# Optimization experiments

Measured on AMD Instinct MI355X. Metric: run time of the kernel, lower is better.

The kernel has to match this reference:

```python
"""Hybrid bidirectional encoder trunk (DEPTH post-norm DeepNorm layers) applied with the same
weights to two request groups.

Inputs : x_prompt (BATCH, SEQ, D_MODEL), x_sample (DEC_BATCH, DEC_SEQ, D_MODEL), per-layer weights
         stacked along a leading DEPTH axis.
Outputs: (y_prompt (BATCH, SEQ, D_MODEL), y_sample (DEC_BATCH, DEC_SEQ, D_MODEL)).

Each layer:
  h   = x @ W_in                       single combined projection, columns split among head groups
  A   = 2-D neighbourhood attention    (4 heads, window min(8,ROWS) x 16, clamped, learned 2-D rel. bias)
  B   = grouped-query attention        (8 q heads / 2 kv heads, RMS-normed q,k, 2-D axial rotary)
  C   = chunked spatial gating (gMLP)  (4 channel groups, u * (W_s LN(v) + b) over 128-token chunks)
  x   = LN1(alpha * x + concat(A,B,C) @ W_out)
  x   = LN2(alpha * x + ExpertChoiceSwiGLU(x))
"""
import jax, jax.numpy as jnp
from jax import lax
import numpy as np

D_MODEL = 1024
BATCH = 4
SEQ = 4096
DEPTH = 4
DEC_BATCH = 16
DEC_SEQ = 4096

GRID_W = 64
HEAD_DIM = D_MODEL // 16
NA_HEADS = 4
NA_KH_MAX = 8
NA_KW = 16
GQA_HEADS = 8
GQA_KV_HEADS = 2
Q_BLOCK = 128
ROPE_THETA = 10000.0
SG_GROUPS = 4
SG_CHUNK = 128
NA_WIDTH = NA_HEADS * HEAD_DIM
GQA_WIDTH = GQA_HEADS * HEAD_DIM
KV_WIDTH = GQA_KV_HEADS * HEAD_DIM
SG_WIDTH = SG_GROUPS * HEAD_DIM
D_MIX = NA_WIDTH + GQA_WIDTH + SG_WIDTH
D_IN = 3 * NA_WIDTH + GQA_WIDTH + 2 * KV_WIDTH + 2 * SG_WIDTH
N_EXPERTS = 16
CAPACITY_FACTOR = 2
D_EXPERT = 2048
LN_EPS = 1e-5
QK_EPS = 1e-6
DN_ALPHA = (2 * DEPTH) ** 0.25
DN_BETA = (8 * DEPTH) ** -0.25


def layer_norm(x, g, b):
    xf = x.astype(jnp.float32)
    mu = jnp.mean(xf, -1, keepdims=True)
    var = jnp.mean(jnp.square(xf - mu), -1, keepdims=True)
    return ((xf - mu) * lax.rsqrt(var + LN_EPS) * g + b).astype(x.dtype)


def rms_norm(x, g):
    xf = x.astype(jnp.float32)
    return (xf * lax.rsqrt(jnp.mean(xf * xf, -1, keepdims=True) + QK_EPS) * g).astype(x.dtype)


def axial_rope_angles(S):
    t = jnp.arange(S)
    row = (t // GRID_W).astype(jnp.float32)
    col = (t % GRID_W).astype(jnp.float32)
    n_freq = HEAD_DIM // 4
    inv = ROPE_THETA ** (-jnp.arange(n_freq, dtype=jnp.float32) / n_freq)
    ang = jnp.concatenate([row[:, None] * inv, col[:, None] * inv], -1)
    return jnp.cos(ang), jnp.sin(ang)


def apply_rope(x, cos, sin):
    xf = x.astype(jnp.float32).reshape(*x.shape[:-1], HEAD_DIM // 2, 2)
    x0, x1 = xf[..., 0], xf[..., 1]
    c = cos[None, :, None, :]
    s = sin[None, :, None, :]
    out = jnp.stack([x0 * c - x1 * s, x0 * s + x1 * c], -1)
    return out.reshape(x.shape).astype(x.dtype)


def neighbourhood_attention(q, k, v, rpb):
    B, S, H, dh = q.shape
    rows = S // GRID_W
    kh = min(NA_KH_MAX, rows)
    qg = q.reshape(B, rows, GRID_W, H, dh)
    kg = k.reshape(B, rows, GRID_W, H, dh)
    vg = v.reshape(B, rows, GRID_W, H, dh)
    col = jnp.arange(GRID_W)
    col_start = jnp.clip(col - NA_KW // 2, 0, GRID_W - NA_KW)
    col_idx = col_start[:, None] + jnp.arange(NA_KW)[None, :]
    dcol = col_idx - col[:, None] + (NA_KW - 1)
    scale = HEAD_DIM ** -0.5

    def row_block(r):
        rs = jnp.clip(r - kh // 2, 0, rows - kh)
        qr = lax.dynamic_index_in_dim(qg, r, axis=1, keepdims=False)
        kb = lax.dynamic_slice_in_dim(kg, rs, kh, axis=1)
        vb = lax.dynamic_slice_in_dim(vg, rs, kh, axis=1)
        kn = kb[:, :, col_idx]
        vn = vb[:, :, col_idx]
        drow = rs + jnp.arange(kh) - r + (NA_KH_MAX - 1)
        bias = rpb[:, drow][:, :, dcol].transpose(0, 2, 1, 3)
        s = jnp.einsum('bwhd,biwjhd->bhwij', qr, kn,
                       preferred_element_type=jnp.float32) * scale + bias[None].astype(jnp.float32)
        p = jax.nn.softmax(s.reshape(B, H, GRID_W, kh * NA_KW), axis=-1)
        p = p.reshape(B, H, GRID_W, kh, NA_KW).astype(vn.dtype)
        return jnp.einsum('bhwij,biwjhd->bwhd', p, vn)

    o = lax.map(row_block, jnp.arange(rows))
    return jnp.moveaxis(o, 0, 1).reshape(B, S, H, dh)


def gqa_attention(q, k, v):
    B, S, H, dh = q.shape
    G = H // GQA_KV_HEADS
    nb = S // Q_BLOCK
    scale = HEAD_DIM ** -0.5
    qb = q.reshape(B, nb, Q_BLOCK, GQA_KV_HEADS, G, dh).transpose(1, 0, 2, 3, 4, 5)

    def block(qi):
        s = jnp.einsum('bqkgd,bskd->bkgqs', qi, k, preferred_element_type=jnp.float32) * scale
        p = jax.nn.softmax(s, axis=-1).astype(v.dtype)
        return jnp.einsum('bkgqs,bskd->bqkgd', p, v)

    o = lax.map(block, qb)
    return o.transpose(1, 0, 2, 3, 4, 5).reshape(B, S, H, dh)


def spatial_gating(u, v, w_s, b_s, g_v, b_v):
    B, S, G, c = v.shape
    vn = layer_norm(v, g_v, b_v)
    nc = S // SG_CHUNK
    vc = vn.reshape(B, nc, SG_CHUNK, G, c)
    mixed = jnp.einsum('gpq,bnqgc->bnpgc', w_s, vc) + b_s.T[None, None, :, :, None]
    return u * mixed.reshape(B, S, G, c)


def token_mixer(x, w_in, rpb, q_norm, k_norm, w_s, b_s, g_v, b_v, w_out, cos, sin):
    B, S, _ = x.shape
    h = x @ w_in
    sizes = (NA_WIDTH, NA_WIDTH, NA_WIDTH, GQA_WIDTH, KV_WIDTH, KV_WIDTH, SG_WIDTH, SG_WIDTH)
    points = [int(p) for p in np.cumsum(sizes)[:-1]]
    qa, ka, va, qb, kb, vb, uc, vc = jnp.split(h, points, axis=-1)

    def heads(t, n):
        return t.reshape(B, S, n, HEAD_DIM)

    ya = neighbourhood_attention(heads(qa, NA_HEADS), heads(ka, NA_HEADS), heads(va, NA_HEADS), rpb)
    qb = apply_rope(rms_norm(heads(qb, GQA_HEADS), q_norm), cos, sin)
    kb = apply_rope(rms_norm(heads(kb, GQA_KV_HEADS), k_norm), cos, sin)
    yb = gqa_attention(qb, kb, heads(vb, GQA_KV_HEADS))
    yc = spatial_gating(jax.nn.gelu(heads(uc, SG_GROUPS)), jax.nn.gelu(heads(vc, SG_GROUPS)),
                        w_s, b_s, g_v, b_v)
    y = jnp.concatenate([ya.reshape(B, S, NA_WIDTH), yb.reshape(B, S, GQA_WIDTH),
                         yc.reshape(B, S, SG_WIDTH)], axis=-1)
    return y @ w_out


def expert_choice_ffn(x, w_router, w_gate, w_up, w_down):
    B, S, D = x.shape
    n = B * S
    cap = CAPACITY_FACTOR * n // N_EXPERTS
    xt = x.reshape(n, D)
    aff = jax.nn.softmax((xt @ w_router).astype(jnp.float32), axis=-1)
    gate, idx = lax.top_k(aff.T, cap)
    xe = xt[idx]
    hid = jax.nn.silu(jnp.einsum('ecd,edf->ecf', xe, w_gate)) * jnp.einsum('ecd,edf->ecf', xe, w_up)
    ye = jnp.einsum('ecf,efd->ecd', hid, w_down) * gate[..., None].astype(x.dtype)
    out = jnp.zeros_like(xt).at[idx.reshape(-1)].add(ye.reshape(-1, D))
    return out.reshape(B, S, D)


def run_trunk(x, ln_in_g, ln_in_b, w_in, na_rpb, q_norm, k_norm, sg_w, sg_b, sg_ln_g, sg_ln_b,
              w_out, ln1_g, ln1_b, w_router, w_gate, w_up, w_down, ln2_g, ln2_b):
    S = x.shape[1]
    cos, sin = axial_rope_angles(S)
    x = layer_norm(x, ln_in_g, ln_in_b)
    for l in range(DEPTH):
        mix = token_mixer(x, w_in[l], na_rpb[l], q_norm[l], k_norm[l], sg_w[l], sg_b[l],
                          sg_ln_g[l], sg_ln_b[l], w_out[l], cos, sin)
        x = layer_norm(DN_ALPHA * x + mix, ln1_g[l], ln1_b[l])
        ffn = expert_choice_ffn(x, w_router[l], w_gate[l], w_up[l], w_down[l])
        x = layer_norm(DN_ALPHA * x + ffn, ln2_g[l], ln2_b[l])
    return x


def setup_inputs(seed: int = 0) -> dict:
    key = jax.random.key(seed)
    ks = jax.random.split(key, 21)
    f32 = jnp.float32

    def nrm(k, shape, scale):
        return jax.random.normal(k, shape, f32) * scale

    def gain(k, shape):
        return 1.0 + 0.02 * jax.random.normal(k, shape, f32)

    return {
        "x_prompt": nrm(ks[0], (BATCH, SEQ, D_MODEL), 1.0),
        "x_sample": nrm(ks[1], (DEC_BATCH, DEC_SEQ, D_MODEL), 1.0),
        "ln_in_g": gain(ks[2], (D_MODEL,)),
        "ln_in_b": nrm(ks[3], (D_MODEL,), 0.02),
        "w_in": nrm(ks[4], (DEPTH, D_MODEL, D_IN), D_MODEL ** -0.5),
        "na_rpb": nrm(ks[5], (DEPTH, NA_HEADS, 2 * NA_KH_MAX - 1, 2 * NA_KW - 1), 0.1),
        "q_norm": gain(ks[6], (DEPTH, HEAD_DIM)),
        "k_norm": gain(ks[7], (DEPTH, HEAD_DIM)),
        "sg_w": nrm(ks[8], (DEPTH, SG_GROUPS, SG_CHUNK, SG_CHUNK), SG_CHUNK ** -0.5),
        "sg_b": gain(ks[9], (DEPTH, SG_GROUPS, SG_CHUNK)),
        "sg_ln_g": gain(ks[10], (DEPTH, SG_GROUPS, HEAD_DIM)),
        "sg_ln_b": nrm(ks[11], (DEPTH, SG_GROUPS, HEAD_DIM), 0.02),
        "w_out": nrm(ks[12], (DEPTH, D_MIX, D_MODEL), DN_BETA * D_MIX ** -0.5),
        "ln1_g": gain(ks[13], (DEPTH, D_MODEL)),
        "ln1_b": nrm(ks[14], (DEPTH, D_MODEL), 0.02),
        "w_router": nrm(ks[15], (DEPTH, D_MODEL, N_EXPERTS), D_MODEL ** -0.5),
        "w_gate": nrm(ks[16], (DEPTH, N_EXPERTS, D_MODEL, D_EXPERT), D_MODEL ** -0.5),
        "w_up": nrm(ks[17], (DEPTH, N_EXPERTS, D_MODEL, D_EXPERT), D_MODEL ** -0.5),
        "w_down": nrm(ks[18], (DEPTH, N_EXPERTS, D_EXPERT, D_MODEL), DN_BETA * D_EXPERT ** -0.5),
        "ln2_g": gain(ks[19], (DEPTH, D_MODEL)),
        "ln2_b": nrm(ks[20], (DEPTH, D_MODEL), 0.02),
    }


def reference(x_prompt, x_sample, ln_in_g, ln_in_b, w_in, na_rpb, q_norm, k_norm, sg_w, sg_b,
              sg_ln_g, sg_ln_b, w_out, ln1_g, ln1_b, w_router, w_gate, w_up, w_down, ln2_g, ln2_b):
    y_prompt = run_trunk(x_prompt, ln_in_g, ln_in_b, w_in, na_rpb, q_norm, k_norm, sg_w, sg_b,
                         sg_ln_g, sg_ln_b, w_out, ln1_g, ln1_b, w_router, w_gate, w_up, w_down,
                         ln2_g, ln2_b)
    y_sample = run_trunk(x_sample, ln_in_g, ln_in_b, w_in, na_rpb, q_norm, k_norm, sg_w, sg_b,
                         sg_ln_g, sg_ln_b, w_out, ln1_g, ln1_b, w_router, w_gate, w_up, w_down,
                         ln2_g, ln2_b)
    return (y_prompt, y_sample)
```

## Files before the change

kernel.hip:

```cpp
#include <hip/hip_runtime.h>
#include <hip/hip_bf16.h>
#include <cstdio>
#include <cstdint>
#ifndef BAL_PROBE
#define BAL_PROBE 0
#endif
#ifndef BAL_PROBE_N
#define BAL_PROBE_N 0
#endif
#ifndef LN1_ROWS
#define LN1_ROWS 4
#endif
#ifndef GQA_MSUM
#define GQA_MSUM false
#endif
namespace pg8 {
#define PG8_LAS __attribute__((address_space(3)))
typedef unsigned short bf16_t;
typedef short bf16x8 __attribute__((ext_vector_type(8)));
typedef float f32x4 __attribute__((ext_vector_type(4)));
typedef unsigned u32x4 __attribute__((ext_vector_type(4)));
typedef int v4i_t __attribute__((ext_vector_type(4)));
typedef int v8i_t __attribute__((ext_vector_type(8)));
constexpr int BM = 256, BK = 64, HALF = 128, HTB = HALF * BK * 2  , STAGE_BYTES = 8 * HTB, NXCD = 8, WGM = 8;
// ... 524 lines not shown
constexpr size_t WS_ROPE = 1 * MiB;
constexpr size_t WS_WSBF = 2 * MiB;
constexpr size_t WS_WIN = 4 * MiB;
constexpr size_t WS_WOUT = 8 * MiB;
constexpr size_t WS_WGU = 16 * MiB;
constexpr size_t WS_WD = 144 * MiB;
constexpr size_t WS_AFF = 208 * MiB;
constexpr size_t WS_SLOTOF = 214 * MiB;
constexpr size_t WS_IDX = 220 * MiB;
constexpr size_t WS_GATE = 221 * MiB;
constexpr size_t WS_STATS = 222 * MiB;
constexpr size_t WS_XB = 224 * MiB;
constexpr size_t WS_H = 384 * MiB;
constexpr size_t WS_SB = 544 * MiB;
constexpr size_t WS_HID = 704 * MiB;
constexpr size_t WS_XB8 = 1344 * MiB;
constexpr size_t WS_VT = 1424 * MiB;
constexpr size_t WS_SET1 = 1468 * MiB;
constexpr size_t WS_DUMMY = 1676 * MiB;
constexpr size_t WS_END = 1676 * MiB;
__device__ __forceinline__ size_t wset(int l) { return (l & 1) ? (WS_SET1 - 2 * MiB) : (size_t)0; }
#ifndef CONV_SPLIT_ITEMS
#define CONV_SPLIT_ITEMS 20480
#endif
constexpr int VTP = SEQ + 64;
constexpr int CW_TMO = 0, CW_BAR = 4096;

constexpr int NWAVES = 8;
constexpr int RING_BYTES = 131072, LDSCTL_OFF = RING_BYTES, MISC_OFF = LDSCTL_OFF + 320, LDS_BYTES = 147456;

__device__ __forceinline__ unsigned f2bf(float f) { unsigned u = __builtin_bit_cast(unsigned, f); return (u + 0x7fffu + ((u >> 16) & 1u)) >> 16; }
__device__ __forceinline__ unsigned pk2(float lo, float hi) { return f2bf(lo) | (f2bf(hi) << 16); }
__device__ __forceinline__ float bf2f(unsigned short b) { return __builtin_bit_cast(float, (unsigned)b << 16); }
template <int O> __device__ __forceinline__ float shx(float v) {
    static_assert(O >= 1 && O < 32, "ds_swizzle bit mode covers xor distances 1..31");
    return __builtin_bit_cast(float, __builtin_amdgcn_ds_swizzle(__builtin_bit_cast(int, v), 0x1f | (O << 10)));
}
__device__ __forceinline__ float sum32(float v) { const auto rr = __builtin_amdgcn_permlane32_swap(__float_as_uint(v), __float_as_uint(v), false, false); return __uint_as_float(rr[0]) + __uint_as_float(rr[1]); }
__device__ __forceinline__ float max32(float v) { const auto rr = __builtin_amdgcn_permlane32_swap(__float_as_uint(v), __float_as_uint(v), false, false); return fmaxf(__uint_as_float(rr[0]), __uint_as_float(rr[1])); }
__device__ __forceinline__ float other32(float v, bool upper) { const auto rr = __builtin_amdgcn_permlane32_swap(__float_as_uint(v), __float_as_uint(v), false, false); return __uint_as_float(upper ? rr[0] : rr[1]); }
__device__ __forceinline__ float wave_sum(float v) {
    v += shx<1>(v); v += shx<2>(v); v += shx<4>(v); v += shx<8>(v); v += shx<16>(v);
    return sum32(v);
}
__device__ __forceinline__ float gelu_tanh(float x) {
    const float u = 0.7978845608028654f * (x + 0.044715f * x * x * x);
    const float e = __builtin_amdgcn_exp2f((2.0f * LOG2E) * u);
    const float th = 1.0f - 2.0f * __builtin_amdgcn_rcpf(e + 1.0f);
    return 0.5f * x * (1.0f + th);
}
__device__ __forceinline__ float clamp8(float v) { return __builtin_amdgcn_fmed3f(v, -440.f, 440.f); }
__device__ __forceinline__ unsigned pk4_fp8(float a, float b, float c, float d) { int w = 0; w = __builtin_amdgcn_cvt_pk_fp8_f32(clamp8(a), clamp8(b), w, false); w = __builtin_amdgcn_cvt_pk_fp8_f32(clamp8(c), clamp8(d), w, true); return (unsigned)w; }
constexpr float WGU_SCALE = 64.f, WD_SCALE = 128.f, HID_SCALE = 8.f, YE_SCALE = 64.f;
__device__ __forceinline__ int crow(int r, int hi) { return (r & 3) + 8 * (r >> 2) + 4 * hi; }
__device__ __forceinline__ s16x4 tr_read(const LAS unsigned char* p) { return __builtin_bit_cast(s16x4, __builtin_amdgcn_ds_read_tr16_b64_v4i16((LAS v4i16_t*)p)); }
#define MFMA32(a, b, c) __builtin_amdgcn_mfma_f32_32x32x16_bf16((a), (b), (c), 0, 0, 0)

using pg8::Unit; using pg8::BM; using pg8::HALF;
__device__ __forceinline__ u32x4 pack8(const f32x4& a, const f32x4& b) { u32x4 w; w.x = pg8::cvt_pk_bf16(a[0], a[1]); w.y = pg8::cvt_pk_bf16(a[2], a[3]); w.z = pg8::cvt_pk_bf16(b[0], b[1]); w.w = pg8::cvt_pk_bf16(b[2], b[3]); return w; }

struct EpiIn {
    static constexpr bool PERM = true, AFTER_DRAIN = false;
    bf16* H; const float* qn; const float* kn; const float* gv; const float* bv; const float* rope; bf16* VT;
    __device__ __forceinline__ void operator()(const f32x4 (&acc)[2][2][4][2], const Unit& u, int wr, int wc, int fr, int fq) const {
        const int pn = u.pn;
        int mode; const float* gain = qn; float osc = 1.f;
        if (pn == 0) { mode = 1; osc = C2; } else if (pn <= 2) mode = 0; else if (pn <= 4) { mode = 2; gain = qn; osc = C2; }
        else if (pn == 5) { if (wc < 2) { mode = 2; gain = kn; osc = 1.f; } else mode = 0; } else if (pn == 6) mode = 3; else mode = 4;
        const int row0 = u.pm * BM + wr * 64 + fr;
        bf16* Hb = H + (size_t)row0 * DIN + pn * 256 + wc * 64 + 8 * fq;
#define EPI_ROWS(BODY) _Pragma("unroll") for (int ai = 0; ai < 2; ++ai) _Pragma("unroll") for (int m = 0; m < 4; ++m) { const int rofs = ai * HALF + m * 16; f32x4 v[2][2]; \
            _Pragma("unroll") for (int bj = 0; bj < 2; ++bj) _Pragma("unroll") for (int n = 0; n < 2; ++n) v[bj][n] = acc[ai][bj][m][n]; \
            BODY \
            bf16* rowp = Hb + (size_t)rofs * DIN; _Pragma("unroll") for (int bj = 0; bj < 2; ++bj) *(u32x4*)(rowp + 32 * bj) = pack8(v[bj][0], v[bj][1]); }
#define EPI_ALL(EXPR) _Pragma("unroll") for (int bj = 0; bj < 2; ++bj) _Pragma("unroll") for (int n = 0; n < 2; ++n) { EXPR }
        if (mode == 5) {
#pragma unroll
            for (int ai = 0; ai < 2; ++ai)
#pragma unroll
                for (int m = 0; m < 4; ++m) { const int t = row0 + ai * HALF + m * 16; bf16* vb = VT + ((size_t)((t >> 12) * 4 + wc) * 64 + 8 * fq) * VTP + (t & (SEQ - 1));
#pragma unroll
                    for (int bj = 0; bj < 2; ++bj)
#pragma unroll
                        for (int n = 0; n < 2; ++n)
#pragma unroll
                            for (int i = 0; i < 4; ++i) vb[(size_t)(32 * bj + 4 * n + i) * VTP] = (bf16)f2bf(acc[ai][bj][m][n][i]); }
        }
        else if (mode == 0) { EPI_ROWS( ; ) }
        else if (mode == 1) { EPI_ROWS( EPI_ALL( v[bj][n] = v[bj][n] * osc; ) ) }
        else if (mode == 2) {
            EPI_ROWS(
                float ss = 0.f;
                EPI_ALL( const f32x4 x = v[bj][n]; ss += (x[0] * x[0] + x[1] * x[1]) + (x[2] * x[2] + x[3] * x[3]); )
                ss += shx<16>(ss); ss = sum32(ss);
                const float rstd = osc * __builtin_amdgcn_rsqf(ss * (1.0f / 64.0f) + QK_EPS);
                const int sp = (row0 + rofs) & (SEQ - 1);
                EPI_ALL(
                    const f32x4 gg = *(const f32x4*)(gain + 32 * bj + 8 * fq + 4 * n);
                    const f32x4 cs = *(const f32x4*)(rope + ((size_t)sp * 32 + 16 * bj + 4 * fq + 2 * n) * 2);
                    const f32x4 x = v[bj][n] * rstd * gg;
                    f32x4 o; o[0] = x[0] * cs[0] - x[1] * cs[1]; o[1] = x[0] * cs[1] + x[1] * cs[0]; o[2] = x[2] * cs[2] - x[3] * cs[3]; o[3] = x[2] * cs[3] + x[3] * cs[2];
                    v[bj][n] = o; )
                asm volatile("" ::: "memory");
            )
        } else if (mode == 3) {
            EPI_ROWS( EPI_ALL( f32x4 x = v[bj][n]; x[0] = gelu_tanh(x[0]); x[1] = gelu_tanh(x[1]); x[2] = gelu_tanh(x[2]); x[3] = gelu_tanh(x[3]); v[bj][n] = x; ) )
        } else {
            EPI_ROWS(
                EPI_ALL( f32x4 x = v[bj][n]; x[0] = gelu_tanh(x[0]); x[1] = gelu_tanh(x[1]); x[2] = gelu_tanh(x[2]); x[3] = gelu_tanh(x[3]); v[bj][n] = x; )
                float sm = 0.f;
                EPI_ALL( const f32x4 x = v[bj][n]; sm += (x[0] + x[1]) + (x[2] + x[3]); )
                sm += shx<16>(sm); sm = sum32(sm);
                const float mean = sm * (1.0f / 64.0f); float q = 0.f;
                EPI_ALL( const f32x4 d = v[bj][n] - mean; v[bj][n] = d; q += (d[0] * d[0] + d[1] * d[1]) + (d[2] * d[2] + d[3] * d[3]); )
                q += shx<16>(q); q = sum32(q);
                const float rstd = __builtin_amdgcn_rsqf(q * (1.0f / 64.0f) + LN_EPS);
                EPI_ALL( const f32x4 gg = *(const f32x4*)(gv + wc * 64 + 32 * bj + 8 * fq + 4 * n); const f32x4 bb = *(const f32x4*)(bv + wc * 64 + 32 * bj + 8 * fq + 4 * n); v[bj][n] = v[bj][n] * rstd * gg + bb; )
                asm volatile("" ::: "memory");
            )
        }
#undef EPI_ROWS
#undef EPI_ALL
    }
};
struct EpiRes {
    static constexpr bool PERM = true, AFTER_DRAIN = false;
    const bf16* XB; bf16* S;
    __device__ __forceinline__ void operator()(const f32x4 (&acc)[2][2][4][2], const Unit& u, int wr, int wc, int fr, int fq) const {
        const int row0 = u.pm * BM + wr * 64 + fr, col0 = u.pn * BM + wc * 32 + 8 * fq;
#pragma unroll
        for (int ai = 0; ai < 2; ++ai)
#pragma unroll
            for (int m = 0; m < 4; ++m) { const size_t ro = (size_t)(row0 + ai * HALF + m * 16) * DM + col0;
#pragma unroll
                for (int bj = 0; bj < 2; ++bj) { const u32x4 xw = *(const u32x4*)(XB + ro + bj * HALF);
                    f32x4 x0, x1; x0[0] = __builtin_bit_cast(float, xw.x << 16); x0[1] = __builtin_bit_cast(float, xw.x & 0xffff0000u); x0[2] = __builtin_bit_cast(float, xw.y << 16); x0[3] = __builtin_bit_cast(float, xw.y & 0xffff0000u);
                    x1[0] = __builtin_bit_cast(float, xw.z << 16); x1[1] = __builtin_bit_cast(float, xw.z & 0xffff0000u); x1[2] = __builtin_bit_cast(float, xw.w << 16); x1[3] = __builtin_bit_cast(float, xw.w & 0xffff0000u);
                    const f32x4 s0 = x0 * DN_ALPHA + acc[ai][bj][m][0], s1 = x1 * DN_ALPHA + acc[ai][bj][m][1];
                    u32x4 o; o.x = pk2(s0[0], s0[1]); o.y = pk2(s0[2], s0[3]); o.z = pk2(s1[0], s1[1]); o.w = pk2(s1[2], s1[3]); *(u32x4*)(S + ro + bj * HALF) = o; } }
    }
};
struct EpiSwiglu {
    static constexpr bool PERM = true, AFTER_DRAIN = false;
    unsigned char* HID;
    __device__ __forceinline__ void operator()(const f32x4 (&acc)[2][2][4][2], const Unit& u, int wr, int wc, int fr, int fq) const {
        const int row0 = u.pm * BM + wr * 64 + fr, col0 = u.pn * 128 + wc * 32 + 8 * fq;
        constexpr float IS = 1.0f / WGU_SCALE, OS = HID_SCALE / WGU_SCALE;
#pragma unroll
// ... 108 lines not shown
__device__ __forceinline__ void store_row(const f32x4 (&v)[4], float* xrow, bf16* xbrow, int lane) {
#pragma unroll
    for (int j = 0; j < 4; ++j) { *(f32x4*)(xrow + 4 * lane + 256 * j) = v[j]; u32x2 w; w.x = pk2(v[j][0], v[j][1]); w.y = pk2(v[j][2], v[j][3]); *(u32x2*)(xbrow + 4 * lane + 256 * j) = w; }
}

__device__ __forceinline__ void store_row_bf(const f32x4 (&v)[4], bf16* xbrow, int lane) {
#pragma unroll
    for (int j = 0; j < 4; ++j) { u32x2 w; w.x = pk2(v[j][0], v[j][1]); w.y = pk2(v[j][2], v[j][3]); *(u32x2*)(xbrow + 4 * lane + 256 * j) = w; }
}
__device__ __forceinline__ void prologue_phase(Frame& F, const float* xp, const float* xs, const float* g, const float* b, float* X, unsigned char* ws) {
    float* rope = (float*)(ws + WS_ROPE);
    for (int i = F.gw * 64 + F.lane; i < SEQ * 32; i += F.NGW * 64) {
        const int s = i >> 5, p = i & 31, fi = p & 15; const float pos = (float)((p < 16) ? (s >> 6) : (s & 63));
        const float inv = powf(10000.0f, -(float)fi / 16.0f); const float ang = pos * inv;
        rope[2 * i] = cosf(ang); rope[2 * i + 1] = sinf(ang);
    }
    bf16* XB = (bf16*)(ws + WS_XB);
    for (int m = F.gw; m < TT; m += F.NGW) {
        const float* src = (m < T_P) ? xp + (size_t)m * DM : xs + (size_t)(m - T_P) * DM;
        f32x4 v[4];
#pragma unroll
        for (int j = 0; j < 4; ++j) v[j] = *(const f32x4*)(src + 4 * F.lane + 256 * j);
        row_ln(v, g, b, F.lane);
        store_row_bf(v, XB + (size_t)m * DM, F.lane);
    }
}

__device__ __forceinline__ float router_reduce(float (&lg)[16], int lane) {
    float r8[8], r4[4], r2[2], r1;
    const bool b5 = lane & 32, b4 = lane & 16, b3 = lane & 8, b2 = lane & 4;
#pragma unroll
    for (int i = 0; i < 8; ++i) { const float snd = b5 ? lg[i] : lg[i + 8], kp = b5 ? lg[i + 8] : lg[i]; r8[i] = kp + other32(snd, b5); }
#pragma unroll
    for (int i = 0; i < 4; ++i) { const float snd = b4 ? r8[i] : r8[i + 4], kp = b4 ? r8[i + 4] : r8[i]; r4[i] = kp + shx<16>(snd); }
#pragma unroll
    for (int i = 0; i < 2; ++i) { const float snd = b3 ? r4[i] : r4[i + 2], kp = b3 ? r4[i + 2] : r4[i]; r2[i] = kp + shx<8>(snd); }
    { const float snd = b2 ? r2[0] : r2[1], kp = b2 ? r2[1] : r2[0]; r1 = kp + shx<4>(snd); }
    r1 += shx<1>(r1); r1 += shx<2>(r1);
    float mx = r1;
    mx = fmaxf(mx, shx<4>(mx)); mx = fmaxf(mx, shx<8>(mx)); mx = fmaxf(mx, shx<16>(mx)); mx = max32(mx);
    const float ex = expf(r1 - mx); float sm = ex;
    sm += shx<4>(sm); sm += shx<8>(sm); sm += shx<16>(sm); sm = sum32(sm);
    return ex / sm;
}
template <bool DRY> __device__ __forceinline__ void ln1_router_phase(Frame& F, const bf16* X, const float* g, const float* b, const float* wr, unsigned char* ws) {
    constexpr int NR = LN1_ROWS;
    LAS float* wl = (LAS float*)F.lds;
    for (int i = F.tid; i < DM * NEXP; i += NWAVES * 64) wl[(i & 15) * DM + (i >> 4)] = wr[i];
    __syncthreads();
    unsigned char* XB8 = ws + (DRY ? WS_DUMMY + 400 * MiB : WS_XB8); float* AFF = (float*)(ws + (DRY ? WS_DUMMY + 500 * MiB : WS_AFF)); float* ST = (float*)(ws + (DRY ? WS_DUMMY : WS_STATS));
    const int lane = F.lane, e_mine = ((lane >> 5) & 1) * 8 + ((lane >> 4) & 1) * 4 + ((lane >> 3) & 1) * 2 + ((lane >> 2) & 1);
    int m = NR * F.gw;
    u32x2 nx[NR][4];
#pragma unroll
    for (int r = 0; r < NR; ++r)
#pragma unroll
        for (int j = 0; j < 4; ++j) nx[r][j] = (u32x2){0u, 0u};
    if (m < TT) {
#pragma unroll
        for (int r = 0; r < NR; ++r)
#pragma unroll
            for (int j = 0; j < 4; ++j) nx[r][j] = *(const u32x2*)(X + (size_t)(m + r) * DM + 4 * lane + 256 * j); }
    for (; m < TT; m += NR * F.NGW) {
        f32x4 v[NR][4];
#pragma unroll
        for (int r = 0; r < NR; ++r)
#pragma unroll
            for (int j = 0; j < 4; ++j) v[r][j] = bf4(nx[r][j]);
        { const int mn = m + NR * F.NGW;
          if (mn < TT) {
#pragma unroll
            for (int r = 0; r < NR; ++r)
#pragma unroll
                for (int j = 0; j < 4; ++j) nx[r][j] = *(const u32x2*)(X + (size_t)(mn + r) * DM + 4 * lane + 256 * j); } }
        float mu[NR], rs[NR];
#pragma unroll
        for (int r = 0; r < NR; ++r) row_ln_stats(v[r], g, b, lane, mu[r], rs[r]);
        if (lane == 0) {
#pragma unroll
            for (int r = 0; r < NR; r += 2) { f32x4 st; st[0] = mu[r]; st[1] = rs[r]; st[2] = mu[r + 1]; st[3] = rs[r + 1]; *(f32x4*)(ST + (size_t)(m + r) * 2) = st; } }
#pragma unroll
        for (int r = 0; r < NR; ++r)
#pragma unroll
// ... 88 lines not shown
    int* IDX = (int*)(ws + WS_IDX); float* GATE = (float*)(ws + WS_GATE); int* SLOTOF = (int*)(ws + WS_SLOTOF);
    const unsigned long long ltmask = (1ull << F.lane) - 1ull;
#pragma unroll
    for (int j = 0; j < NPT; ++j) {
        unsigned vv = v[j]; asm volatile("" : "+v"(vv));
        const bool gt = vv > thr, eq = vv == thr;
        const unsigned long long bg = __ballot(gt), be = __ballot(eq);
        const unsigned gb = (unsigned)__popcll(bg & ltmask), eb = (unsigned)__popcll(be & ltmask);
        const unsigned eq_rank = run_eq + eb;
        const bool sel = gt || (eq && eq_rank < need_eq);
        const unsigned slot = run_gt + gb + (eq_rank < need_eq ? eq_rank : need_eq);
        const int tok = tokbase + base + j * 64;
        if (sel) { IDX[slotbase + slot] = tok; GATE[slotbase + slot] = __builtin_bit_cast(float, vv); }
        SLOTOF[(size_t)e * TT + tok] = sel ? (int)(slotbase + slot) : -1;
        run_gt += (unsigned)__popcll(bg); run_eq += (unsigned)__popcll(be); asm volatile("" : "+v"(run_gt), "+v"(run_eq));
    }
    __syncthreads();
}
__device__ __forceinline__ void topk_phase(Frame& F, unsigned char* ws) {
    if (blockIdx.x >= 32) return;
    const int g = blockIdx.x >> 4, e = blockIdx.x & 15;
    const unsigned* aff = (const unsigned*)(ws + WS_AFF);
    if (g == 0) topk_block<T_P / 512>(F, aff + (size_t)e * T_P, CAP_P, e * CAP_P, 0, e, ws);
    else        topk_block<T_S / 512>(F, aff + (size_t)16 * T_P + (size_t)e * T_S, CAP_S, ROWS_P + e * CAP_S, T_P, e, ws);
}

__device__ __forceinline__ void gather_phase(Frame& F, unsigned char* ws) {
    const int* IDX = (const int*)(ws + WS_IDX); const unsigned char* XB8 = ws + WS_XB8; unsigned char* XE = ws + WS_H;
    for (int r = F.gw; r < ROWS_E; r += F.NGW) { const int tok = IDX[r];
        *(u32x4*)(XE + (size_t)r * DM + 16 * F.lane) = *(const u32x4*)(XB8 + (size_t)tok * DM + 16 * F.lane); }
}

template <bool DRY> __device__ __forceinline__ void combine_phase(Frame& F, float* X, const bf16* SB, const float* g1, const float* b1, const float* g, const float* b, unsigned char* ws, bool last_layer) {
    const int* SLOTOF = (const int*)(ws + WS_SLOTOF); const unsigned char* YE = ws + WS_H; bf16* XB = (bf16*)(ws + (DRY ? WS_DUMMY + 400 * MiB : WS_XB)); float* Xo = DRY ? (float*)(ws + WS_DUMMY) : X;
    const int lane = F.lane;
    int m = 2 * F.gw;
    int so_n = (m < TT) ? SLOTOF[(size_t)(lane & 15) * TT + m + ((lane >> 4) & 1)] : -1;
    for (; m < TT; m += 2 * F.NGW) {
        const int so = so_n; const int mn = m + 2 * F.NGW;
        so_n = (mn < TT) ? SLOTOF[(size_t)(lane & 15) * TT + mn + ((lane >> 4) & 1)] : -1;
        f32x4 v0[4], v1[4];
#pragma unroll
        for (int j = 0; j < 4; ++j) { v0[j] = bf4(*(const u32x2*)(SB + (size_t)m * DM + 4 * lane + 256 * j)); v1[j] = bf4(*(const u32x2*)(SB + (size_t)(m + 1) * DM + 4 * lane + 256 * j)); }
        { const f32x4 st = *(const f32x4*)((const float*)(ws + WS_STATS) + (size_t)m * 2);
#pragma unroll
          for (int j = 0; j < 4; ++j) { const f32x4 gg = *(const f32x4*)(g1 + 4 * lane + 256 * j) * DN_ALPHA, bb = *(const f32x4*)(b1 + 4 * lane + 256 * j) * DN_ALPHA;
              v0[j] = (v0[j] - st[0]) * st[1] * gg + bb; v1[j] = (v1[j] - st[2]) * st[3] * gg + bb; } }
        constexpr int CK = 4;
        unsigned m0 = (unsigned)__ballot(so >= 0); unsigned m1 = (m0 >> 16) & 0xffffu; m0 &= 0xffffu;
        unsigned w0[CK][4], w1[CK][4]; float f0[CK], f1[CK];
#pragma unroll
        for (int k = 0; k < CK; ++k) {
            const int e0 = m0 ? __builtin_ctz(m0) : 0, e1 = m1 ? __builtin_ctz(m1) : 0;
            const int sl0 = __builtin_amdgcn_readlane(so, e0), sl1 = __builtin_amdgcn_readlane(so, 16 + e1);
            const size_t r0 = (size_t)(m0 ? sl0 : 0) * DM, r1 = (size_t)(m1 ? sl1 : 0) * DM;
            f0[k] = m0 ? (1.0f / YE_SCALE) : 0.f; f1[k] = m1 ? (1.0f / YE_SCALE) : 0.f;
#pragma unroll
            for (int j = 0; j < 4; ++j) { w0[k][j] = *(const unsigned*)(YE + r0 + 4 * lane + 256 * j); w1[k][j] = *(const unsigned*)(YE + r1 + 4 * lane + 256 * j); }
            m0 &= m0 - 1; m1 &= m1 - 1;
        }
#pragma unroll
        for (int k = 0; k < CK; ++k)
#pragma unroll
            for (int j = 0; j < 4; ++j) {
                { const f32x2v lo = __builtin_amdgcn_cvt_pk_f32_fp8((int)w0[k][j], false), hi = __builtin_amdgcn_cvt_pk_f32_fp8((int)w0[k][j], true);
                  v0[j][0] += lo[0] * f0[k]; v0[j][1] += lo[1] * f0[k]; v0[j][2] += hi[0] * f0[k]; v0[j][3] += hi[1] * f0[k]; }
                { const f32x2v lo = __builtin_amdgcn_cvt_pk_f32_fp8((int)w1[k][j], false), hi = __builtin_amdgcn_cvt_pk_f32_fp8((int)w1[k][j], true);
// ... 154 lines not shown
        }
    }
    __syncthreads();
}
typedef float f32x4_t __attribute__((ext_vector_type(4)));
#define MFMA16(a, b, c) __builtin_amdgcn_mfma_f32_16x16x32_bf16((a), (b), (c), 0, 0, 0)
constexpr int NA_VP = 144;
__device__ __forceinline__ void na_wave(const bf16* __restrict__ H, const LAS unsigned char* vl, bf16* __restrict__ Y, const LAS float* rpbh, int b, int hd, int rr, int rs, int qb4, int lane) {
    const int n16 = lane & 15, g = lane >> 4;
    const int c0 = 16 * qb4, w0 = (16 * qb4 - 8 < 0) ? 0 : (16 * qb4 - 8 > 32 ? 32 : 16 * qb4 - 8);
    const size_t t0 = (size_t)b * SEQ, qtok = t0 + rr * 64 + c0 + n16;
    bf16x8 qf[2];
#pragma unroll
    for (int ks = 0; ks < 2; ++ks) qf[ks] = *(const bf16x8*)(H + qtok * DIN + H_NAQ + 64 * hd + 32 * ks + 8 * g);
    f32x4_t s[16];
    const bf16* kb = H + (t0 + rs * 64 + w0 + 8 * (n16 >> 2) + (n16 & 3)) * DIN + H_NAK + 64 * hd + 8 * g;
    {
        bf16x8 kf[16][2];
#pragma unroll
        for (int T = 0; T < 16; ++T) { const bf16* kp = kb + (size_t)((T >> 1) * 64 + 4 * (T & 1)) * DIN; kf[T][0] = *(const bf16x8*)kp; kf[T][1] = *(const bf16x8*)(kp + 32); }
        asm volatile("" ::: "memory");
#pragma unroll
        for (int T = 0; T < 16; ++T) { f32x4_t z = {0.f, 0.f, 0.f, 0.f}; z = MFMA16(kf[T][0], qf[0], z); s[T] = MFMA16(kf[T][1], qf[1], z); }
    }
    const int qc = c0 + n16, cs = qc - 8 < 0 ? 0 : (qc - 8 > 48 ? 48 : qc - 8);
    const LAS float* tb[8];
#pragma unroll
    for (int j = 0; j < 8; ++j) { const int kc = w0 + 8 * g + 4 * (j >> 2) + (j & 3); const bool ok = (unsigned)(kc - cs) < 16u; tb[j] = rpbh + (rs - rr + 7) * 32 + (ok ? kc - qc + 15 : 31); }
    float mx = -1e30f;
#pragma unroll
    for (int T = 0; T < 16; ++T)
#pragma unroll
        for (int i = 0; i < 4; ++i) { const float v = s[T][i] + tb[(T & 1) * 4 + i][(T >> 1) * 32]; s[T][i] = v; mx = fmaxf(mx, v); }
    mx = fmaxf(mx, shx<16>(mx)); mx = max32(mx);
    float sum = 0.f;
#pragma unroll
    for (int T = 0; T < 16; ++T)
#pragma unroll
        for (int i = 0; i < 4; ++i) { const float p = __builtin_amdgcn_exp2f(s[T][i] - mx); s[T][i] = p; sum += p; }
    sum += shx<16>(sum); sum = sum32(sum);
    f32x4_t o[4];
#pragma unroll
    for (int db = 0; db < 4; ++db) o[db] = (f32x4_t){0.f, 0.f, 0.f, 0.f};
    const LAS unsigned char* vb = vl + (w0 + 8 * g + (n16 >> 2)) * NA_VP + (n16 & 3) * 8;
#pragma unroll
    for (int kr = 0; kr < 8; ++kr) {
        u32x4 pw; pw.x = pg8::cvt_pk_bf16(s[2 * kr][0], s[2 * kr][1]); pw.y = pg8::cvt_pk_bf16(s[2 * kr][2], s[2 * kr][3]);
        pw.z = pg8::cvt_pk_bf16(s[2 * kr + 1][0], s[2 * kr + 1][1]); pw.w = pg8::cvt_pk_bf16(s[2 * kr + 1][2], s[2 * kr + 1][3]);
        const bf16x8 pb = __builtin_bit_cast(bf16x8, pw);
#pragma unroll
        for (int db = 0; db < 4; ++db) { const LAS unsigned char* vp = vb + (kr * 64) * NA_VP + db * 32;
            const s16x4 lo = tr_read(vp), hi = tr_read(vp + 4 * NA_VP);
            o[db] = MFMA16(__builtin_shufflevector(lo, hi, 0, 1, 2, 3, 4, 5, 6, 7), pb, o[db]); }
    }
    const float rl = 1.0f / sum;
    bf16* yp = Y + qtok * DM + Y_NA + 64 * hd + 4 * g;
#pragma unroll
    for (int db = 0; db < 4; ++db) { u32x2 w; w.x = pg8::cvt_pk_bf16(o[db][0] * rl, o[db][1] * rl); w.y = pg8::cvt_pk_bf16(o[db][2] * rl, o[db][3] * rl); *(u32x2*)(yp + 16 * db) = w; }
}
__device__ __forceinline__ void na_part(Frame& F, int l, const float* na_rpb, unsigned char* ws) {
    const bf16* H = (const bf16*)(ws + WS_H); bf16* Y = (bf16*)(ws + WS_HID);
    LAS float* rpbl = (LAS float*)(F.lds + 90112);
    for (int i = F.tid; i < 4 * 15 * 32; i += 512) { const int c = i & 31, hr = i >> 5; rpbl[i] = (c < 31) ? na_rpb[(size_t)l * 4 * 15 * 31 + hr * 31 + c] * LOG2E : -1e30f; }
    LAS unsigned char* vl = F.lds;
    u32x4 stg[9];
#define NA_VSRC(id_) (H + ((size_t)((id_) >> 7) * SEQ + (2 * ((id_) & 31) - 4 < 0 ? 0 : (2 * ((id_) & 31) - 4 > 56 ? 56 : 2 * ((id_) & 31) - 4)) * 64) * DIN + H_NAV + 64 * (((id_) >> 5) & 3))
    if (F.vcu < NBATCH * 4 * 32) { const bf16* vsrc = NA_VSRC(F.vcu);
#pragma unroll
        for (int i = 0; i < 9; ++i) { const int idx = F.tid + 512 * i, tok = idx >> 3, ch = idx & 7; stg[i] = *(const u32x4*)(vsrc + (size_t)tok * DIN + ch * 8); } }
    for (int id = F.vcu; id < NBATCH * 4 * 32; id += F.G) {
        const int rp = id & 31, hd = (id >> 5) & 3, b = id >> 7, rr0 = 2 * rp;
        const int sb = rr0 - 4 < 0 ? 0 : (rr0 - 4 > 56 ? 56 : rr0 - 4);
        __syncthreads();
// ... 108 lines not shown
            if (l == 0) REPEAT(REPP) { FRAME(); KArgP k = KA(); prologue_phase(F, k->in[0], k->in[1], k->in[2], k->in[3], k->out, k->ws); }
            SEAM();
        }
        if (IN(1)) REPEAT(REP1) {
            FRAME(); KArgP k = KA(); unsigned char* ws = k->ws;
            pg8::Gemm g{(const bf16*)(ws + WS_XB), (const bf16*)(ws + wset(l) + WS_WIN), TT, DIN, DM, 0};
            pg8::RotOrder S; S.init(TT, DIN, F.G, (int)blockIdx.x);
            EpiIn E{(bf16*)(ws + WS_H), k->in[6] + l * 64, k->in[7] + l * 64, k->in[10] + l * 256, k->in[11] + l * 256, (const float*)(ws + WS_ROPE), (bf16*)(ws + WS_VT)};
            pg8::gemm_phase<EpiIn, pg8::RotOrder, true, true, false, false, false, true>(F.lds, g, S, E, F.tid);
            SEAM();
        }
        if (IN(2)) REPEAT(REP2) {
            REPEAT(REP2A) { FRAME(); KArgP k = KA(); sgu_part(F, l, k->in[9], k->ws); }
            REPEAT(REP2B) { FRAME(); KArgP k = KA(); gqa_part(F.vcu, F.G, F.tid, (char*)lds, k->ws, k->in[6] + l * 64, k->in[7] + l * 64); }
            REPEAT(REP2C) { FRAME(); KArgP k = KA(); na_part(F, l, k->in[5], k->ws); }
            SEAM();
        }
        if (IN(3)) {
            REPEAT(REP3 - 1) {
                FRAME(); KArgP k = KA(); unsigned char* ws = k->ws;
                pg8::Gemm g{(const bf16*)(ws + WS_HID), (const bf16*)(ws + wset(l) + WS_WOUT), TT, DM, DM, 0};
                pg8::StaticOrder S; S.init(TT, DM, F.G, (int)blockIdx.x);
                EpiRes E{(const bf16*)(ws + WS_XB), (bf16*)(ws + WS_DUMMY)};
                pg8::gemm_phase<EpiRes, pg8::StaticOrder, true, true, false, false, false, true>(F.lds, g, S, E, F.tid);
                SEAM();
            }
            FRAME(); KArgP k = KA(); unsigned char* ws = k->ws;
            pg8::Gemm g{(const bf16*)(ws + WS_HID), (const bf16*)(ws + wset(l) + WS_WOUT), TT, DM, DM, 0};
            pg8::StaticOrder S; S.init(TT, DM, F.G, (int)blockIdx.x);
            EpiRes E{(const bf16*)(ws + WS_XB), (bf16*)(ws + WS_SB)};
            pg8::gemm_phase<EpiRes, pg8::StaticOrder, true, true, false, false, false, true>(F.lds, g, S, E, F.tid);
            SEAM();
        }
        if (IN(4)) { REPEAT(REP4 - 1) { FRAME(); KArgP k = KA(); ln1_router_phase<true>(F, (const bf16*)(k->ws + WS_SB), k->in[13] + l * DM, k->in[14] + l * DM, k->in[15] + (size_t)l * DM * NEXP, k->ws); SEAM(); }
            FRAME(); KArgP k = KA(); ln1_router_phase<false>(F, (const bf16*)(k->ws + WS_SB), k->in[13] + l * DM, k->in[14] + l * DM, k->in[15] + (size_t)l * DM * NEXP, k->ws); SEAM(); }
        if (IN(5)) REPEAT(REP5) { FRAME(); KArgP k = KA(); topk_phase(F, k->ws);
            if (l + 1 < NLAYER && blockIdx.x >= 32) { FRAME(); KArgP k2 = KA(); conv_phase(F, l + 1, k2->in[4], k2->in[12], k2->in[16], k2->in[17], k2->in[18], k2->in[8], k2->ws, 0, CONV_SPLIT_ITEMS, (blockIdx.x - 32) * NWAVES + F.wave, (gridDim.x - 32) * NWAVES, false); }
            SEAM(); }
        if (IN(7)) REPEAT(REP7) {
            FRAME(); KArgP k = KA(); unsigned char* ws = k->ws;
            pg8::Gemm g{(const bf16*)(ws + WS_XB8), (const bf16*)(ws + wset(l) + WS_WGU), ROWS_E, 4096, DM / 2, (size_t)4096 * DM, (const int*)(ws + WS_IDX)};
            pg8::StaticOrder S; S.init(ROWS_E, 4096, F.G, (int)blockIdx.x);
            EpiSwiglu E{ws + WS_HID};
            pg8::gemm_phase<EpiSwiglu, pg8::StaticOrder, true, true, true, true, true, true>(F.lds, g, S, E, F.tid);
            SEAM();
        }
        if (IN(8)) REPEAT(REP8) {
            FRAME(); KArgP k = KA(); unsigned char* ws = k->ws;
            pg8::Gemm g{(const bf16*)(ws + WS_HID), (const bf16*)(ws + wset(l) + WS_WD), ROWS_E, DM, DEXP / 2, (size_t)DM * DEXP};
            pg8::StaticOrder S; S.init(ROWS_E, DM, F.G, (int)blockIdx.x);
            EpiDown E{ws + WS_H, (const float*)(ws + WS_GATE)};
            pg8::gemm_phase<EpiDown, pg8::StaticOrder, true, true, true, true, false, true>(F.lds, g, S, E, F.tid);
            SEAM();
        }
#if BAL_PROBE_N
        if (IN(8)) REPEAT(BAL_PROBE_N) {
            FRAME(); KArgP k = KA(); unsigned char* ws = k->ws;
            pg8::Gemm g{(const bf16*)(ws + WS_HID), (const bf16*)(ws + wset(l) + WS_WD), ROWS_E, DM, DEXP / 2, (size_t)DM * DEXP};
            pg8::StaticOrder S; S.init(ROWS_E, DM, F.G, (int)blockIdx.x);
            EpiDown E{ws + WS_DUMMY, (const float*)(ws + WS_GATE)};
            pg8::gemm_phase<EpiDown, pg8::StaticOrder, true, true, true, true, false, (BAL_PROBE != 0)>(F.lds, g, S, E, F.tid);
            SEAM();
        }
#endif
        if (IN(9)) { REPEAT(REP9 - 1) { FRAME(); KArgP k = KA(); combine_phase<true>(F, k->out, (const bf16*)(k->ws + WS_SB), k->in[13] + l * DM, k->in[14] + l * DM, k->in[19] + l * DM, k->in[20] + l * DM, k->ws, l + 1 == NLAYER); SEAM(); }
            FRAME(); KArgP k = KA(); combine_phase<false>(F, k->out, (const bf16*)(k->ws + WS_SB), k->in[13] + l * DM, k->in[14] + l * DM, k->in[19] + l * DM, k->in[20] + l * DM, k->ws, l + 1 == NLAYER);
            if (l + 1 < NLAYER) { FRAME(); KArgP k = KA(); conv_phase(F, l + 1, k->in[4], k->in[12], k->in[16], k->in[17], k->in[18], k->in[8], k->ws, CONV_SPLIT_ITEMS, 1 << 30, F.gw, F.NGW, true); }
            SEAM(); }
// ... 31 lines not shown
```

Before: 11.10 ms.

## Compute LN1 router logits with MFMA using split-bf16 gain-folded weights

```diff
diff --git a/kernel.hip b/kernel.hip
--- a/kernel.hip
+++ b/kernel.hip
@@ -580,15 +580,17 @@
 __device__ __forceinline__ unsigned f2bf(float f) { unsigned u = __builtin_bit_cast(unsigned, f); return (u + 0x7fffu + ((u >> 16) & 1u)) >> 16; }
 __device__ __forceinline__ unsigned pk2(float lo, float hi) { return f2bf(lo) | (f2bf(hi) << 16); }
 __device__ __forceinline__ float bf2f(unsigned short b) { return __builtin_bit_cast(float, (unsigned)b << 16); }
-template <int O> __device__ __forceinline__ float shx(float v) {
-    static_assert(O >= 1 && O < 32, "ds_swizzle bit mode covers xor distances 1..31");
-    return __builtin_bit_cast(float, __builtin_amdgcn_ds_swizzle(__builtin_bit_cast(int, v), 0x1f | (O << 10)));
-}
+template <int CTRL> __device__ __forceinline__ float dppf(float v) { return __builtin_bit_cast(float, __builtin_amdgcn_update_dpp(0, __builtin_bit_cast(int, v), CTRL, 0xf, 0xf, false)); }
+template <int O> __device__ __forceinline__ float shx(float v) { static_assert(O == 1 || O == 2, "exact xor partners: 1, 2"); return dppf<(O == 1) ? 0xB1 : 0x4E>(v); }
+template <int O> __device__ __forceinline__ float shm(float v) { static_assert(O == 4 || O == 8, "mirror partners: 4 -> lane ^ 7, 8 -> lane ^ 15"); return dppf<(O == 4) ? 0x141 : 0x140>(v); }
+__device__ __forceinline__ float sum16(float v) { const auto rr = __builtin_amdgcn_permlane16_swap(__float_as_uint(v), __float_as_uint(v), false, false); return __uint_as_float(rr[0]) + __uint_as_float(rr[1]); }
+__device__ __forceinline__ float max16(float v) { const auto rr = __builtin_amdgcn_permlane16_swap(__float_as_uint(v), __float_as_uint(v), false, false); return fmaxf(__uint_as_float(rr[0]), __uint_as_float(rr[1])); }
+__device__ __forceinline__ float other16(float v, bool odd_row) { const auto rr = __builtin_amdgcn_permlane16_swap(__float_as_uint(v), __float_as_uint(v), false, false); return __uint_as_float(odd_row ? rr[0] : rr[1]); }
 __device__ __forceinline__ float sum32(float v) { const auto rr = __builtin_amdgcn_permlane32_swap(__float_as_uint(v), __float_as_uint(v), false, false); return __uint_as_float(rr[0]) + __uint_as_float(rr[1]); }
 __device__ __forceinline__ float max32(float v) { const auto rr = __builtin_amdgcn_permlane32_swap(__float_as_uint(v), __float_as_uint(v), false, false); return fmaxf(__uint_as_float(rr[0]), __uint_as_float(rr[1])); }
 __device__ __forceinline__ float other32(float v, bool upper) { const auto rr = __builtin_amdgcn_permlane32_swap(__float_as_uint(v), __float_as_uint(v), false, false); return __uint_as_float(upper ? rr[0] : rr[1]); }
 __device__ __forceinline__ float wave_sum(float v) {
-    v += shx<1>(v); v += shx<2>(v); v += shx<4>(v); v += shx<8>(v); v += shx<16>(v);
+    v += shx<1>(v); v += shx<2>(v); v += shm<4>(v); v += shm<8>(v); v = sum16(v);
     return sum32(v);
 }
 __device__ __forceinline__ float gelu_tanh(float x) {
@@ -640,7 +642,7 @@
             EPI_ROWS(
                 float ss = 0.f;
                 EPI_ALL( const f32x4 x = v[bj][n]; ss += (x[0] * x[0] + x[1] * x[1]) + (x[2] * x[2] + x[3] * x[3]); )
-                ss += shx<16>(ss); ss = sum32(ss);
+                ss = sum16(ss); ss = sum32(ss);
                 const float rstd = osc * __builtin_amdgcn_rsqf(ss * (1.0f / 64.0f) + QK_EPS);
                 const int sp = (row0 + rofs) & (SEQ - 1);
                 EPI_ALL(
@@ -658,10 +660,10 @@
                 EPI_ALL( f32x4 x = v[bj][n]; x[0] = gelu_tanh(x[0]); x[1] = gelu_tanh(x[1]); x[2] = gelu_tanh(x[2]); x[3] = gelu_tanh(x[3]); v[bj][n] = x; )
                 float sm = 0.f;
                 EPI_ALL( const f32x4 x = v[bj][n]; sm += (x[0] + x[1]) + (x[2] + x[3]); )
-                sm += shx<16>(sm); sm = sum32(sm);
+                sm = sum16(sm); sm = sum32(sm);
                 const float mean = sm * (1.0f / 64.0f); float q = 0.f;
                 EPI_ALL( const f32x4 d = v[bj][n] - mean; v[bj][n] = d; q += (d[0] * d[0] + d[1] * d[1]) + (d[2] * d[2] + d[3] * d[3]); )
-                q += shx<16>(q); q = sum32(q);
+                q = sum16(q); q = sum32(q);
                 const float rstd = __builtin_amdgcn_rsqf(q * (1.0f / 64.0f) + LN_EPS);
                 EPI_ALL( const f32x4 gg = *(const f32x4*)(gv + wc * 64 + 32 * bj + 8 * fq + 4 * n); const f32x4 bb = *(const f32x4*)(bv + wc * 64 + 32 * bj + 8 * fq + 4 * n); v[bj][n] = v[bj][n] * rstd * gg + bb; )
                 asm volatile("" ::: "memory");
@@ -836,23 +838,94 @@
 #pragma unroll
     for (int i = 0; i < 8; ++i) { const float snd = b5 ? lg[i] : lg[i + 8], kp = b5 ? lg[i + 8] : lg[i]; r8[i] = kp + other32(snd, b5); }
 #pragma unroll
-    for (int i = 0; i < 4; ++i) { const float snd = b4 ? r8[i] : r8[i + 4], kp = b4 ? r8[i + 4] : r8[i]; r4[i] = kp + shx<16>(snd); }
-#pragma unroll
-    for (int i = 0; i < 2; ++i) { const float snd = b3 ? r4[i] : r4[i + 2], kp = b3 ? r4[i + 2] : r4[i]; r2[i] = kp + shx<8>(snd); }
-    { const float snd = b2 ? r2[0] : r2[1], kp = b2 ? r2[1] : r2[0]; r1 = kp + shx<4>(snd); }
+    for (int i = 0; i < 4; ++i) { const float snd = b4 ? r8[i] : r8[i + 4], kp = b4 ? r8[i + 4] : r8[i]; r4[i] = kp + other16(snd, b4); }
+#pragma unroll
+    for (int i = 0; i < 2; ++i) { const float snd = b3 ? r4[i] : r4[i + 2], kp = b3 ? r4[i + 2] : r4[i]; r2[i] = kp + shm<8>(snd); }
+    { const float snd = b2 ? r2[0] : r2[1], kp = b2 ? r2[1] : r2[0]; r1 = kp + shm<4>(snd); }
     r1 += shx<1>(r1); r1 += shx<2>(r1);
     float mx = r1;
-    mx = fmaxf(mx, shx<4>(mx)); mx = fmaxf(mx, shx<8>(mx)); mx = fmaxf(mx, shx<16>(mx)); mx = max32(mx);
+    mx = fmaxf(mx, shm<4>(mx)); mx = fmaxf(mx, shm<8>(mx)); mx = max16(mx); mx = max32(mx);
     const float ex = expf(r1 - mx); float sm = ex;
-    sm += shx<4>(sm); sm += shx<8>(sm); sm += shx<16>(sm); sm = sum32(sm);
+    sm += shm<4>(sm); sm += shm<8>(sm); sm = sum16(sm); sm = sum32(sm);
     return ex / sm;
+}
+template <bool DRY> __device__ __forceinline__ void ln1_router_mfma(Frame& F, const bf16* X, const float* g, const float* b, const float* wr, unsigned char* ws) {
+    constexpr int WP = 2064;
+    LAS unsigned char* WH = F.lds; LAS unsigned char* WL = F.lds + 16 * WP;
+    LAS float* GB = (LAS float*)(F.lds + 2 * 16 * WP);
+    LAS float* PART = GB + 2048;
+    LAS float* CST = PART + 1024;
+    LAS float* WST = CST + 32 + F.wave * 32;
+    { const int e = F.tid & 15, part = F.tid >> 4; float sg = 0.f, sb = 0.f;
+      for (int i = 0; i < 32; ++i) { const int c = part * 32 + i; const float w = wr[c * 16 + e]; const float wp = g[c] * w;
+          const unsigned hi = f2bf(wp); const float hif = __builtin_bit_cast(float, hi << 16); const unsigned lo = f2bf(wp - hif);
+          *(LAS unsigned short*)(WH + e * WP + c * 2) = (unsigned short)hi; *(LAS unsigned short*)(WL + e * WP + c * 2) = (unsigned short)lo;
+          sg += hif + __builtin_bit_cast(float, lo << 16); sb += b[c] * w; }
+      PART[part * 16 + e] = sg; PART[512 + part * 16 + e] = sb; }
+    for (int i = F.tid; i < DM; i += NWAVES * 64) { GB[i] = g[i]; GB[DM + i] = b[i]; }
+    __syncthreads();
+    if (F.tid < 32) { const int e = F.tid & 15, which = F.tid >> 4; float a = 0.f; for (int p2 = 0; p2 < 32; ++p2) a += PART[which * 512 + p2 * 16 + e]; CST[which * 16 + e] = a; }
+    __syncthreads();
+    unsigned char* XB8 = ws + (DRY ? WS_DUMMY + 16 * MiB : WS_XB8); float* AFF = (float*)(ws + (DRY ? WS_DUMMY + 100 * MiB : WS_AFF)); float* ST = (float*)(ws + (DRY ? WS_DUMMY : WS_STATS));
+    const int lane = F.lane, r16 = lane & 15, q = lane >> 4;
+    const float Ge = CST[r16], Bce = CST[16 + r16];
+    constexpr int NBLK = TT / 16;
+    const int blo = (int)((long)NBLK * F.vcu / F.G), bhi = (int)((long)NBLK * (F.vcu + 1) / F.G);
+    for (int blk = blo + F.wave; blk < bhi; blk += NWAVES) {
+        const int m0 = blk * 16;
+        const bf16* src = X + (size_t)(m0 + r16) * DM + 16 * q;
+        u32x4 sr[32];
+#pragma unroll
+        for (int t = 0; t < 16; ++t) { sr[2 * t] = *(const u32x4*)(src + 64 * t); sr[2 * t + 1] = *(const u32x4*)(src + 64 * t + 8); }
+        f32x4 acc = (f32x4){0.f, 0.f, 0.f, 0.f}; float s1 = 0.f, s2 = 0.f;
+        const LAS unsigned char* wh = WH + r16 * WP + 32 * q; const LAS unsigned char* wl = WL + r16 * WP + 32 * q;
+#pragma unroll
+        for (int u = 0; u < 32; ++u) { const u32x4 w = sr[u];
+            const bf16x8 bh = *(const LAS bf16x8*)(wh + (u >> 1) * 128 + (u & 1) * 16), bl = *(const LAS bf16x8*)(wl + (u >> 1) * 128 + (u & 1) * 16);
+            const bf16x8 a = __builtin_bit_cast(bf16x8, w);
+            acc = __builtin_amdgcn_mfma_f32_16x16x32_bf16(a, bh, acc, 0, 0, 0); acc = __builtin_amdgcn_mfma_f32_16x16x32_bf16(a, bl, acc, 0, 0, 0);
+#pragma unroll
+            for (int d = 0; d < 4; ++d) { const float x0 = __builtin_bit_cast(float, w[d] << 16), x1 = __builtin_bit_cast(float, w[d] & 0xffff0000u); s1 += x0 + x1; s2 = fmaf(x0, x0, s2); s2 = fmaf(x1, x1, s2); }
+            if ((u & 3) == 3) asm volatile("" ::: "memory"); }
+        s1 = sum16(s1); s1 = sum32(s1); s2 = sum16(s2); s2 = sum32(s2);
+        const float mean = s1 * (1.f / DM); const float rstd = 1.f / sqrtf(fmaxf(s2 * (1.f / DM) - mean * mean, 0.f) + LN_EPS);
+        if (q == 0) { f32x2v st; st[0] = mean; st[1] = rstd; *(f32x2v*)(ST + (size_t)(m0 + r16) * 2) = st; WST[r16] = mean; WST[16 + r16] = rstd; }
+        asm volatile("s_waitcnt lgkmcnt(0)" ::: "memory");
+        const f32x4 mu4 = *(const LAS f32x4*)(WST + 4 * q), rs4 = *(const LAS f32x4*)(WST + 16 + 4 * q);
+        f32x4 af;
+#pragma unroll
+        for (int i = 0; i < 4; ++i) { const float lg = rs4[i] * (acc[i] - mu4[i] * Ge) + Bce;
+            float mx = lg; mx = fmaxf(mx, shx<1>(mx)); mx = fmaxf(mx, shx<2>(mx)); mx = fmaxf(mx, shm<4>(mx)); mx = fmaxf(mx, shm<8>(mx));
+            const float ex = expf(lg - mx); float sm = ex; sm += shx<1>(sm); sm += shx<2>(sm); sm += shm<4>(sm); sm += shm<8>(sm);
+            af[i] = ex / sm; }
+        { const int m = m0 + 4 * q; const size_t off = (m < T_P) ? (size_t)r16 * T_P + m : (size_t)16 * T_P + (size_t)r16 * T_S + (m - T_P);
+          *(f32x4*)(AFF + off) = af; }
+        asm volatile("" ::: "memory");
+#pragma unroll
+        for (int u = 0; u < 32; ++u) asm volatile("" : "+v"(sr[u]));
+        const float nmr = -mean * rstd;
+        unsigned char* dst = XB8 + (size_t)(m0 + r16) * DM + 16 * q;
+#pragma unroll
+        for (int t = 0; t < 16; ++t) { u32x4 o;
+#pragma unroll
+            for (int h = 0; h < 2; ++h) { const u32x4 w = sr[2 * t + h]; const LAS float* gp = GB + 64 * t + 16 * q + 8 * h;
+                const f32x4 g0 = *(const LAS f32x4*)gp, g1 = *(const LAS f32x4*)(gp + 4), b0 = *(const LAS f32x4*)(gp + DM), b1 = *(const LAS f32x4*)(gp + DM + 4);
+                float x[8];
+#pragma unroll
+                for (int d = 0; d < 4; ++d) { x[2 * d] = fmaf(__builtin_bit_cast(float, w[d] << 16), rstd, nmr); x[2 * d + 1] = fmaf(__builtin_bit_cast(float, w[d] & 0xffff0000u), rstd, nmr); }
+                const unsigned p0 = pk4_fp8(fmaf(x[0], g0[0], b0[0]), fmaf(x[1], g0[1], b0[1]), fmaf(x[2], g0[2], b0[2]), fmaf(x[3], g0[3], b0[3]));
+                const unsigned p1 = pk4_fp8(fmaf(x[4], g1[0], b1[0]), fmaf(x[5], g1[1], b1[1]), fmaf(x[6], g1[2], b1[2]), fmaf(x[7], g1[3], b1[3]));
+                if (h == 0) { o.x = p0; o.y = p1; } else { o.z = p0; o.w = p1; } }
+            *(u32x4*)(dst + 64 * t) = o; asm volatile("" ::: "memory"); }
+    }
+    __syncthreads();
 }
 template <bool DRY> __device__ __forceinline__ void ln1_router_phase(Frame& F, const bf16* X, const float* g, const float* b, const float* wr, unsigned char* ws) {
     constexpr int NR = LN1_ROWS;
     LAS float* wl = (LAS float*)F.lds;
     for (int i = F.tid; i < DM * NEXP; i += NWAVES * 64) wl[(i & 15) * DM + (i >> 4)] = wr[i];
     __syncthreads();
-    unsigned char* XB8 = ws + (DRY ? WS_DUMMY + 400 * MiB : WS_XB8); float* AFF = (float*)(ws + (DRY ? WS_DUMMY + 500 * MiB : WS_AFF)); float* ST = (float*)(ws + (DRY ? WS_DUMMY : WS_STATS));
+    unsigned char* XB8 = ws + (DRY ? WS_DUMMY + 16 * MiB : WS_XB8); float* AFF = (float*)(ws + (DRY ? WS_DUMMY + 100 * MiB : WS_AFF)); float* ST = (float*)(ws + (DRY ? WS_DUMMY : WS_STATS));
     const int lane = F.lane, e_mine = ((lane >> 5) & 1) * 8 + ((lane >> 4) & 1) * 4 + ((lane >> 3) & 1) * 2 + ((lane >> 2) & 1);
     int m = NR * F.gw;
     u32x2 nx[NR][4];
@@ -1007,7 +1080,7 @@
 }
 
 template <bool DRY> __device__ __forceinline__ void combine_phase(Frame& F, float* X, const bf16* SB, const float* g1, const float* b1, const float* g, const float* b, unsigned char* ws, bool last_layer) {
-    const int* SLOTOF = (const int*)(ws + WS_SLOTOF); const unsigned char* YE = ws + WS_H; bf16* XB = (bf16*)(ws + (DRY ? WS_DUMMY + 400 * MiB : WS_XB)); float* Xo = DRY ? (float*)(ws + WS_DUMMY) : X;
+    const int* SLOTOF = (const int*)(ws + WS_SLOTOF); const unsigned char* YE = ws + WS_H; bf16* XB = (bf16*)(ws + (DRY ? WS_DUMMY + 16 * MiB : WS_XB)); float* Xo = DRY ? (float*)(ws + WS_DUMMY + 16 * MiB) : X;
     const int lane = F.lane;
     int m = 2 * F.gw;
     int so_n = (m < TT) ? SLOTOF[(size_t)(lane & 15) * TT + m + ((lane >> 4) & 1)] : -1;
@@ -1228,13 +1301,13 @@
     for (int T = 0; T < 16; ++T)
 #pragma unroll
         for (int i = 0; i < 4; ++i) { const float v = s[T][i] + tb[(T & 1) * 4 + i][(T >> 1) * 32]; s[T][i] = v; mx = fmaxf(mx, v); }
-    mx = fmaxf(mx, shx<16>(mx)); mx = max32(mx);
+    mx = max16(mx); mx = max32(mx);
     float sum = 0.f;
 #pragma unroll
     for (int T = 0; T < 16; ++T)
 #pragma unroll
         for (int i = 0; i < 4; ++i) { const float p = __builtin_amdgcn_exp2f(s[T][i] - mx); s[T][i] = p; sum += p; }
-    sum += shx<16>(sum); sum = sum32(sum);
+    sum = sum16(sum); sum = sum32(sum);
     f32x4_t o[4];
 #pragma unroll
     for (int db = 0; db < 4; ++db) o[db] = (f32x4_t){0.f, 0.f, 0.f, 0.f};
@@ -1409,8 +1482,8 @@
             pg8::gemm_phase<EpiRes, pg8::StaticOrder, true, true, false, false, false, true>(F.lds, g, S, E, F.tid);
             SEAM();
         }
-        if (IN(4)) { REPEAT(REP4 - 1) { FRAME(); KArgP k = KA(); ln1_router_phase<true>(F, (const bf16*)(k->ws + WS_SB), k->in[13] + l * DM, k->in[14] + l * DM, k->in[15] + (size_t)l * DM * NEXP, k->ws); SEAM(); }
-            FRAME(); KArgP k = KA(); ln1_router_phase<false>(F, (const bf16*)(k->ws + WS_SB), k->in[13] + l * DM, k->in[14] + l * DM, k->in[15] + (size_t)l * DM * NEXP, k->ws); SEAM(); }
+        if (IN(4)) { REPEAT(REP4 - 1) { FRAME(); KArgP k = KA(); ln1_router_mfma<true>(F, (const bf16*)(k->ws + WS_SB), k->in[13] + l * DM, k->in[14] + l * DM, k->in[15] + (size_t)l * DM * NEXP, k->ws); SEAM(); }
+            FRAME(); KArgP k = KA(); ln1_router_mfma<false>(F, (const bf16*)(k->ws + WS_SB), k->in[13] + l * DM, k->in[14] + l * DM, k->in[15] + (size_t)l * DM * NEXP, k->ws); SEAM(); }
         if (IN(5)) REPEAT(REP5) { FRAME(); KArgP k = KA(); topk_phase(F, k->ws);
             if (l + 1 < NLAYER && blockIdx.x >= 32) { FRAME(); KArgP k2 = KA(); conv_phase(F, l + 1, k2->in[4], k2->in[12], k2->in[16], k2->in[17], k2->in[18], k2->in[8], k2->ws, 0, CONV_SPLIT_ITEMS, (blockIdx.x - 32) * NWAVES + F.wave, (gridDim.x - 32) * NWAVES, false); }
             SEAM(); }
```

Result: no change. 10.93 ms (-1.6%).
